# Optimization experiments

Measured on AMD Instinct MI355X. Metric: run time of the kernel, lower is better.

## Reference

```python
import math
import jax, jax.numpy as jnp
from jax import lax
import numpy as np

D_MODEL = 1024
BATCH = 8
SEQ = 4096
DEPTH = 4

MEM_LEN = 256
SSM_WIDTH = D_MODEL // 2
SSM_GROUP = 16
SSM_GROUPS = SSM_WIDTH // SSM_GROUP
SSM_STATE = 64
DT_MIN = 1e-3
DT_MAX = 1e-1
MLA_HEADS = 8
MLA_NOPE = 64
MLA_ROPE = 32
MLA_V = 64
MLA_Q_RANK = 256
MLA_KV_RANK = 128
MLA_WIDTH = MLA_HEADS * MLA_V
ROPE_THETA = 10000.0
Q_BLOCK = 128
X_HEADS = 4
X_HEAD_DIM = 128
X_WIDTH = X_HEADS * X_HEAD_DIM
N_BRANCH = 3
IN_WIDTHS = (SSM_WIDTH, SSM_WIDTH, MLA_Q_RANK, MLA_KV_RANK, MLA_ROPE, MLA_WIDTH, X_WIDTH, X_WIDTH, N_BRANCH * D_MODEL)
D_IN = sum(IN_WIDTHS)
ALPHA = (2 * DEPTH) ** 0.25
BETA = (8 * DEPTH) ** -0.25
NORM_EPS = 1e-5
POS_OFFSET_MAX = 1024


def _layer_norm(x, g, b):
    xf = x.astype(jnp.float32)
    mu = jnp.mean(xf, axis=-1, keepdims=True)
    var = jnp.mean(jnp.square(xf - mu), axis=-1, keepdims=True)
    y = (xf - mu) * lax.rsqrt(var + NORM_EPS) * g.astype(jnp.float32) + b.astype(jnp.float32)
    return y.astype(x.dtype)


def _rms_norm(x, g):
    xf = x.astype(jnp.float32)
    y = xf * lax.rsqrt(jnp.mean(jnp.square(xf), axis=-1, keepdims=True) + NORM_EPS) * g.astype(jnp.float32)
    return y.astype(x.dtype)


def _rope_tables(positions):
    inv_freq = ROPE_THETA ** (-jnp.arange(0, MLA_ROPE, 2, dtype=jnp.float32) / MLA_ROPE)
    ang = positions.astype(jnp.float32)[..., None] * inv_freq
    return jnp.cos(ang)[:, :, None, :], jnp.sin(ang)[:, :, None, :]


def _apply_rope(t, cos, sin):
    tf = t.astype(jnp.float32)
    t1, t2 = jnp.split(tf, 2, axis=-1)
    out = jnp.concatenate([t1 * cos - t2 * sin, t1 * sin + t2 * cos], axis=-1)
    return out.astype(t.dtype)


def _complex_scan_combine(e1, e2):
    a1r, a1i, b1r, b1i = e1
    a2r, a2i, b2r, b2i = e2
    ar = a1r * a2r - a1i * a2i
    ai = a1r * a2i + a1i * a2r
    br = a2r * b1r - a2i * b1i + b2r
    bi = a2r * b1i + a2i * b1r + b2i
    return ar, ai, br, bi


def _s5_ssm(u, a_re, a_im, log_dt, b_re, b_im, c_re, c_im, d_skip):
    bsz, s, _ = u.shape
    f32 = jnp.float32
    uf = u.astype(f32).reshape(bsz, s, SSM_GROUPS, SSM_GROUP)
    dt = jnp.exp(log_dt.astype(f32))[:, None]
    lr, li = a_re.astype(f32), a_im.astype(f32)
    mag = jnp.exp(lr * dt)
    lb_re = mag * jnp.cos(li * dt)
    lb_im = mag * jnp.sin(li * dt)
    nr, ni = lb_re - 1.0, lb_im
    den = lr * lr + li * li
    f_re = (nr * lr + ni * li) / den
    f_im = (ni * lr - nr * li) / den
    br, bi = b_re.astype(f32), b_im.astype(f32)
    bb_re = f_re[..., None] * br - f_im[..., None] * bi
    bb_im = f_re[..., None] * bi + f_im[..., None] * br
    bu_re = jnp.einsum('bsgc,gpc->bsgp', uf, bb_re)
    bu_im = jnp.einsum('bsgc,gpc->bsgp', uf, bb_im)
    a_re_t = jnp.broadcast_to(lb_re, bu_re.shape)
    a_im_t = jnp.broadcast_to(lb_im, bu_im.shape)
    _, _, h_re, h_im = lax.associative_scan(_complex_scan_combine, (a_re_t, a_im_t, bu_re, bu_im), axis=1)
    y = (jnp.einsum('bsgp,gcp->bsgc', h_re, c_re.astype(f32))
         - jnp.einsum('bsgp,gcp->bsgc', h_im, c_im.astype(f32)))
    y = y.reshape(bsz, s, SSM_WIDTH) + d_skip.astype(f32) * u.astype(f32)
    return y.astype(u.dtype)


def _s5_glu(y, w_glu, b_glu):
    g = jax.nn.gelu(y)
    a, b = jnp.split(g @ w_glu + b_glu, 2, axis=-1)
    return a * jax.nn.sigmoid(b)


def _mla_attention(c_q, c_kv, k_rope_in, q_norm, w_uq, kv_norm, w_ukv, cos, sin):
    bsz, s, _ = c_q.shape
    q = (_rms_norm(c_q, q_norm) @ w_uq).reshape(bsz, s, MLA_HEADS, MLA_NOPE + MLA_ROPE)
    q_nope = q[..., :MLA_NOPE]
    q_rope = _apply_rope(q[..., MLA_NOPE:], cos, sin)
    kv = (_rms_norm(c_kv, kv_norm) @ w_ukv).reshape(bsz, s, MLA_HEADS, MLA_NOPE + MLA_V)
    k_nope, v = kv[..., :MLA_NOPE], kv[..., MLA_NOPE:]
    k_rope = _apply_rope(k_rope_in[:, :, None, :], cos, sin)[:, :, 0, :]
    scale = (MLA_NOPE + MLA_ROPE) ** -0.5
    neg = jnp.finfo(jnp.float32).min
    outs = []
    for blk in range(s // Q_BLOCK):
        q0 = blk * Q_BLOCK
        kend = q0 + Q_BLOCK
        sc = (jnp.einsum('bqhd,bkhd->bhqk', q_nope[:, q0:kend], k_nope[:, :kend])
              + jnp.einsum('bqhr,bkr->bhqk', q_rope[:, q0:kend], k_rope[:, :kend]))
        sc = sc.astype(jnp.float32) * scale
        causal = (q0 + jnp.arange(Q_BLOCK))[:, None] >= jnp.arange(kend)[None, :]
        p = jax.nn.softmax(jnp.where(causal, sc, neg), axis=-1)
        outs.append(jnp.einsum('bhqk,bkhd->bqhd', p.astype(v.dtype), v[:, :kend]))
    return jnp.concatenate(outs, axis=1).reshape(bsz, s, MLA_WIDTH)


def _memory_attention(q_in, mem, w_mem_kv):
    bsz, s, _ = q_in.shape
    m = mem.shape[1]
    kv = (mem @ w_mem_kv).reshape(bsz, m, 2, X_HEADS, X_HEAD_DIM)
    k, v = kv[:, :, 0], kv[:, :, 1]
    q = q_in.reshape(bsz, s, X_HEADS, X_HEAD_DIM)
    sc = jnp.einsum('bshd,bmhd->bhsm', q, k).astype(jnp.float32) * X_HEAD_DIM ** -0.5
    p = jax.nn.softmax(sc, axis=-1)
    return jnp.einsum('bhsm,bmhd->bshd', p.astype(v.dtype), v).reshape(bsz, s, X_WIDTH)


def setup_inputs(seed: int = 0) -> dict:
    key = jax.random.key(seed)
    ks = jax.random.split(key, 26)
    f32 = jnp.float32

    def nrm(k, shape, scale):
        return scale * jax.random.normal(k, shape, f32)

    x = nrm(ks[0], (BATCH, SEQ, D_MODEL), 1.0)
    mem = nrm(ks[1], (BATCH, MEM_LEN, D_MODEL), 1.0)
    offsets = jax.random.randint(ks[2], (BATCH, 1), 0, POS_OFFSET_MAX, dtype=jnp.int32)
    positions = offsets + jnp.arange(SEQ, dtype=jnp.int32)[None, :]
    w_in = nrm(ks[3], (DEPTH, D_MODEL, D_IN), D_MODEL ** -0.5)
    b_gate = nrm(ks[4], (DEPTH, N_BRANCH * D_MODEL), 0.01)
    ssm_a_re = -0.5 + nrm(ks[5], (DEPTH, SSM_GROUPS, SSM_STATE), 0.01)
    ssm_a_im = math.pi * jnp.arange(SSM_STATE, dtype=f32) + nrm(ks[6], (DEPTH, SSM_GROUPS, SSM_STATE), 0.01)
    ssm_log_dt = jax.random.uniform(ks[7], (DEPTH, SSM_GROUPS), f32, math.log(DT_MIN), math.log(DT_MAX))
    ssm_b_re = nrm(ks[8], (DEPTH, SSM_GROUPS, SSM_STATE, SSM_GROUP), (2 * SSM_GROUP) ** -0.5)
    ssm_b_im = nrm(ks[9], (DEPTH, SSM_GROUPS, SSM_STATE, SSM_GROUP), (2 * SSM_GROUP) ** -0.5)
    ssm_c_re = nrm(ks[10], (DEPTH, SSM_GROUPS, SSM_GROUP, SSM_STATE), (2 * SSM_STATE) ** -0.5)
    ssm_c_im = nrm(ks[11], (DEPTH, SSM_GROUPS, SSM_GROUP, SSM_STATE), (2 * SSM_STATE) ** -0.5)
    ssm_d = nrm(ks[12], (DEPTH, SSM_WIDTH), 1.0)
    w_glu = nrm(ks[13], (DEPTH, SSM_WIDTH, 2 * SSM_WIDTH), SSM_WIDTH ** -0.5)
    b_glu = nrm(ks[14], (DEPTH, 2 * SSM_WIDTH), 0.01)
    mla_q_norm = 1.0 + nrm(ks[15], (DEPTH, MLA_Q_RANK), 0.01)
    w_uq = nrm(ks[16], (DEPTH, MLA_Q_RANK, MLA_HEADS * (MLA_NOPE + MLA_ROPE)), MLA_Q_RANK ** -0.5)
    mla_kv_norm = 1.0 + nrm(ks[17], (DEPTH, MLA_KV_RANK), 0.01)
    w_ukv = nrm(ks[18], (DEPTH, MLA_KV_RANK, MLA_HEADS * (MLA_NOPE + MLA_V)), MLA_KV_RANK ** -0.5)
    w_mem_kv = nrm(ks[19], (DEPTH, D_MODEL, 2 * X_WIDTH), D_MODEL ** -0.5)
    p_ssm = nrm(ks[20], (DEPTH, SSM_WIDTH, D_MODEL), BETA * SSM_WIDTH ** -0.5)
    p_mla = nrm(ks[21], (DEPTH, MLA_WIDTH, D_MODEL), BETA * MLA_WIDTH ** -0.5)
    p_mem = nrm(ks[22], (DEPTH, X_WIDTH, D_MODEL), BETA * X_WIDTH ** -0.5)
    w_out = nrm(ks[23], (DEPTH, D_MODEL, D_MODEL), BETA * D_MODEL ** -0.5)
    ln_g = 1.0 + nrm(ks[24], (DEPTH, D_MODEL), 0.01)
    ln_b = nrm(ks[25], (DEPTH, D_MODEL), 0.01)
    return {'x': x, 'mem': mem, 'positions': positions, 'w_in': w_in, 'b_gate': b_gate,
            'ssm_a_re': ssm_a_re, 'ssm_a_im': ssm_a_im, 'ssm_log_dt': ssm_log_dt,
            'ssm_b_re': ssm_b_re, 'ssm_b_im': ssm_b_im, 'ssm_c_re': ssm_c_re, 'ssm_c_im': ssm_c_im,
            'ssm_d': ssm_d, 'w_glu': w_glu, 'b_glu': b_glu,
            'mla_q_norm': mla_q_norm, 'w_uq': w_uq, 'mla_kv_norm': mla_kv_norm, 'w_ukv': w_ukv,
            'w_mem_kv': w_mem_kv, 'p_ssm': p_ssm, 'p_mla': p_mla, 'p_mem': p_mem,
            'w_out': w_out, 'ln_g': ln_g, 'ln_b': ln_b}


def reference(x, mem, positions, w_in, b_gate, ssm_a_re, ssm_a_im, ssm_log_dt, ssm_b_re, ssm_b_im,
              ssm_c_re, ssm_c_im, ssm_d, w_glu, b_glu, mla_q_norm, w_uq, mla_kv_norm, w_ukv,
              w_mem_kv, p_ssm, p_mla, p_mem, w_out, ln_g, ln_b):
    bsz, s, d = x.shape
    cos, sin = _rope_tables(positions)
    split_points = np.cumsum(IN_WIDTHS)[:-1].tolist()
    for l in range(DEPTH):
        proj = x @ w_in[l]
        u, z_ssm, c_q, c_kv, k_rope, z_mla, q_mem, z_mem, gate_logits = jnp.split(proj, split_points, axis=-1)
        gates = jax.nn.sigmoid((gate_logits + b_gate[l]).astype(jnp.float32)).astype(x.dtype)
        gates = gates.reshape(bsz, s, N_BRANCH, d)
        y_ssm = _s5_ssm(u, ssm_a_re[l], ssm_a_im[l], ssm_log_dt[l], ssm_b_re[l], ssm_b_im[l],
                        ssm_c_re[l], ssm_c_im[l], ssm_d[l])
        y_ssm = _s5_glu(y_ssm, w_glu[l], b_glu[l]) * jax.nn.silu(z_ssm)
        y_mla = _mla_attention(c_q, c_kv, k_rope, mla_q_norm[l], w_uq[l], mla_kv_norm[l], w_ukv[l], cos, sin)
        y_mla = y_mla * jax.nn.silu(z_mla)
        y_mem = _memory_attention(q_mem, mem, w_mem_kv[l]) * jax.nn.silu(z_mem)
        merged = (gates[:, :, 0] * (y_ssm @ p_ssm[l])
                  + gates[:, :, 1] * (y_mla @ p_mla[l])
                  + gates[:, :, 2] * (y_mem @ p_mem[l]))
        x = _layer_norm(ALPHA * x + merged @ w_out[l], ln_g[l], ln_b[l])
    return x
```

## Files before the change

### kernel.hip

```cpp
#include <hip/hip_runtime.h>
#include <hip/hip_cooperative_groups.h>
#include <cstdio>
#include <cstdint>
namespace cg = cooperative_groups;

#ifndef MK_MULTI
#define MK_MULTI 0
#endif

#ifndef PROBE_JOB
#define PROBE_JOB 0
#endif
#ifndef K1MASK
#define K1MASK 15
#endif
#ifndef PHMASK
#define PHMASK 255
#endif
#define LAS __attribute__((address_space(3)))
typedef unsigned short bf16_t;
typedef short bf16x8 __attribute__((ext_vector_type(8)));
typedef float f32x2 __attribute__((ext_vector_type(2)));
typedef float f32x4 __attribute__((ext_vector_type(4)));
typedef float f32x16 __attribute__((ext_vector_type(16)));
// ... 141 lines not shown
        E(acc, cur, wr, wc, fr, fq);
        if (!has_next) break;
        if (!E.keep(cur)) {
#pragma unroll
        for (int a = 0; a < 2; ++a)
#pragma unroll
            for (int b = 0; b < 2; ++b)
#pragma unroll
                for (int m = 0; m < 4; ++m)
#pragma unroll
                    for (int n = 0; n < 2; ++n) acc[a][b][m][n] = (f32x4){0.f, 0.f, 0.f, 0.f};
        }
        cur = nxt; cA = nA; cB = nB; ++ui;
        if (wr == 1) PG8_BAR;
    }
    PG8_WAIT_V(0);
    PG8_BAR;
#undef PG8_SA
#undef PG8_SB
#undef PG8_STAGE
#undef PG8_LDA
#undef PG8_LDB
#undef PG8_MMA
#undef PG8_WAIT_V
#undef PG8_WAIT_L
#undef PG8_BAR
#undef PG8_SCHED
}
typedef f32x4 Acc[2][2][4][2];
#define EPI_ROW(u, ai, m) ((u).pm * 256 + (ai) * 128 + wr * 64 + (m) * 16 + fr)
#define EPI_COL(u, bj) ((u).pn * 256 + (bj) * 128 + wc * 32 + 8 * fq)

struct EpiIn {
    bf16_t* PA; float* SQP; float* SKP; bf16_t* KR; const float* ROPE;
    __device__ __forceinline__ bool keep(const Unit&) const { return false; }
    __device__ __forceinline__ void operator()(Acc& acc, const Unit& u, int wr, int wc, int fr, int fq) const {
        const int pn = u.pn; const bool act = (pn == 2 || pn == 3 || pn == 6 || pn == 7 || pn == 10 || pn == 11);
#pragma unroll
        for (int ai = 0; ai < 2; ++ai)
#pragma unroll
            for (int m = 0; m < 4; ++m) { const int row = EPI_ROW(u, ai, m); bf16_t* rowp = PA + (size_t)row * PAW + EPI_COL(u, 0);
#pragma unroll
                for (int bj = 0; bj < 2; ++bj) { f32x4 v0 = acc[ai][bj][m][0], v1 = acc[ai][bj][m][1];
                    if (act) {
#pragma unroll
                        for (int e = 0; e < 4; ++e) { v0[e] = siluf_(v0[e]); v1[e] = siluf_(v1[e]); } }
                    u32x4 w; w.x = cvtpk(v0[0], v0[1]); w.y = cvtpk(v0[2], v0[3]); w.z = cvtpk(v1[0], v1[1]); w.w = cvtpk(v1[2], v1[3]);
                    *(u32x4*)(rowp + bj * 128) = w; }
                if (pn == 4 || pn == 5) {
                    float s = 0.f;
#pragma unroll
                    for (int bj = 0; bj < 2; ++bj) if (pn == 4 || bj == 0) {
#pragma unroll
                        for (int n = 0; n < 2; ++n) { const f32x4 x = acc[ai][bj][m][n]; s += (x[0] * x[0] + x[1] * x[1]) + (x[2] * x[2] + x[3] * x[3]); } }
                    s += __shfl_xor(s, 16); s += __shfl_xor(s, 32);
                    if (fq == 0) (pn == 4 ? SQP : SKP)[(size_t)row * 4 + wc] = s;
                    if (pn == 5 && wc == 0) {
                        f32x4 o[2];
#pragma unroll
                        for (int n = 0; n < 2; ++n) { const f32x4 v = acc[ai][1][m][n]; const f32x4 cs = *(const f32x4*)(ROPE + (size_t)row * 32 + 2 * (4 * fq + 2 * n));
                            o[n][0] = v[0] * cs[0] - v[1] * cs[1]; o[n][1] = v[0] * cs[1] + v[1] * cs[0]; o[n][2] = v[2] * cs[2] - v[3] * cs[3]; o[n][3] = v[2] * cs[3] + v[3] * cs[2]; }
                        u32x4 w; w.x = cvtpk(o[0][0], o[0][1]); w.y = cvtpk(o[0][2], o[0][3]); w.z = cvtpk(o[1][0], o[1][1]); w.w = cvtpk(o[1][2], o[1][3]);
                        *(u32x4*)(KR + (size_t)row * 32 + 8 * fq) = w;
                    }
                }
                asm volatile("" ::: "memory");
            }
    }
};
struct EpiPlain {
    bf16_t* O; int ldc;
    __device__ __forceinline__ bool keep(const Unit&) const { return false; }
    __device__ __forceinline__ void operator()(Acc& acc, const Unit& u, int wr, int wc, int fr, int fq) const {
#pragma unroll
        for (int ai = 0; ai < 2; ++ai)
#pragma unroll
            for (int m = 0; m < 4; ++m) { bf16_t* rowp = O + (size_t)EPI_ROW(u, ai, m) * ldc + EPI_COL(u, 0);
#pragma unroll
                for (int bj = 0; bj < 2; ++bj) { const f32x4 v0 = acc[ai][bj][m][0], v1 = acc[ai][bj][m][1];
                    u32x4 w; w.x = cvtpk(v0[0], v0[1]); w.y = cvtpk(v0[2], v0[3]); w.z = cvtpk(v1[0], v1[1]); w.w = cvtpk(v1[2], v1[3]);
                    *(u32x4*)(rowp + bj * 128) = w; } }
    }
};
struct EpiGate {
    bf16_t* G; const float* bias;
    __device__ __forceinline__ bool keep(const Unit&) const { return false; }
    __device__ __forceinline__ void operator()(Acc& acc, const Unit& u, int wr, int wc, int fr, int fq) const {
        f32x4 bv[2][2];
#pragma unroll
        for (int bj = 0; bj < 2; ++bj)
#pragma unroll
            for (int n = 0; n < 2; ++n) bv[bj][n] = *(const f32x4*)(bias + EPI_COL(u, bj) + 4 * n);
#pragma unroll
        for (int ai = 0; ai < 2; ++ai)
#pragma unroll
            for (int m = 0; m < 4; ++m) { bf16_t* rowp = G + (size_t)EPI_ROW(u, ai, m) * PAW + EPI_COL(u, 0);
#pragma unroll
                for (int bj = 0; bj < 2; ++bj) { f32x4 v0 = acc[ai][bj][m][0] + bv[bj][0], v1 = acc[ai][bj][m][1] + bv[bj][1];
#pragma unroll
                    for (int e = 0; e < 4; ++e) { v0[e] = sigmoidf_(v0[e]); v1[e] = sigmoidf_(v1[e]); }
                    u32x4 w; w.x = cvtpk(v0[0], v0[1]); w.y = cvtpk(v0[2], v0[3]); w.z = cvtpk(v1[0], v1[1]); w.w = cvtpk(v1[2], v1[3]);
                    *(u32x4*)(rowp + bj * 128) = w; }
                asm volatile("" ::: "memory"); }
    }
};
struct EpiQ {
    bf16_t* Q; const float* SQP; const float* ROPE;
    __device__ __forceinline__ bool keep(const Unit&) const { return false; }
    __device__ __forceinline__ void operator()(Acc& acc, const Unit& u, int wr, int wc, int fr, int fq) const {
#pragma unroll
        for (int ai = 0; ai < 2; ++ai)
#pragma unroll
            for (int m = 0; m < 4; ++m) { const int row = EPI_ROW(u, ai, m); const f32x4 sq = *(const f32x4*)(SQP + (size_t)row * 4);
                const float sr = 1.0f / sqrtf(((sq[0] + sq[1]) + (sq[2] + sq[3])) * (1.0f / 256.0f) + LN_EPS);
#pragma unroll
                for (int bj = 0; bj < 2; ++bj) { const int col = EPI_COL(u, bj); f32x4 v[2];
#pragma unroll
                    for (int n = 0; n < 2; ++n) { v[n] = acc[ai][bj][m][n] * sr; const int d = (col + 4 * n) % 96;
                        if (d >= 64) { const f32x4 cs = *(const f32x4*)(ROPE + (size_t)row * 32 + (d - 64)); const f32x4 t = v[n];
                            v[n][0] = t[0] * cs[0] - t[1] * cs[1]; v[n][1] = t[0] * cs[1] + t[1] * cs[0]; v[n][2] = t[2] * cs[2] - t[3] * cs[3]; v[n][3] = t[2] * cs[3] + t[3] * cs[2]; } }
                    u32x4 w; w.x = cvtpk(v[0][0], v[0][1]); w.y = cvtpk(v[0][2], v[0][3]); w.z = cvtpk(v[1][0], v[1][1]); w.w = cvtpk(v[1][2], v[1][3]);
                    *(u32x4*)(Q + (size_t)row * 768 + col) = w; }
                asm volatile("" ::: "memory"); }
    }
};
struct EpiKV {
    bf16_t* KN; bf16_t* V; const float* SKP;
    __device__ __forceinline__ bool keep(const Unit&) const { return false; }
    __device__ __forceinline__ void operator()(Acc& acc, const Unit& u, int wr, int wc, int fr, int fq) const {
#pragma unroll
        for (int ai = 0; ai < 2; ++ai)
#pragma unroll
            for (int m = 0; m < 4; ++m) { const int row = EPI_ROW(u, ai, m); const f32x4 sq = *(const f32x4*)(SKP + (size_t)row * 4);
                const float sr = 1.0f / sqrtf(((sq[0] + sq[1]) + (sq[2] + sq[3])) * (1.0f / 128.0f) + LN_EPS);
#pragma unroll
                for (int bj = 0; bj < 2; ++bj) { const int head = 2 * u.pn + bj, local = wc * 32 + 8 * fq; const f32x4 v0 = acc[ai][bj][m][0] * sr, v1 = acc[ai][bj][m][1] * sr;
                    u32x4 w; w.x = cvtpk(v0[0], v0[1]); w.y = cvtpk(v0[2], v0[3]); w.z = cvtpk(v1[0], v1[1]); w.w = cvtpk(v1[2], v1[3]);
                    bf16_t* dst = (wc < 2) ? KN + (size_t)row * 512 + head * 64 + local : V + (size_t)row * 512 + head * 64 + (local - 64);
                    *(u32x4*)dst = w; }
                asm volatile("" ::: "memory"); }
    }
};
struct EpiGlu {
    bf16_t* PA; const float* bglu;
    __device__ __forceinline__ bool keep(const Unit&) const { return false; }
    __device__ __forceinline__ void operator()(Acc& acc, const Unit& u, int wr, int wc, int fr, int fq) const {
        const int j0 = 128 * u.pn + wc * 32 + 8 * fq;
        f32x4 ba[2], bb[2];
#pragma unroll
        for (int n = 0; n < 2; ++n) { ba[n] = *(const f32x4*)(bglu + j0 + 4 * n); bb[n] = *(const f32x4*)(bglu + 512 + j0 + 4 * n); }
#pragma unroll
        for (int ai = 0; ai < 2; ++ai)
#pragma unroll
            for (int m = 0; m < 4; ++m) { bf16_t* p = PA + (size_t)EPI_ROW(u, ai, m) * PAW + C_ZS + j0; const u32x4 z = *(const u32x4*)p; float y[8];
#pragma unroll
                for (int n = 0; n < 2; ++n) { const f32x4 a = acc[ai][0][m][n] + ba[n], b = acc[ai][1][m][n] + bb[n];
#pragma unroll
                    for (int e = 0; e < 4; ++e) y[4 * n + e] = a[e] * sigmoidf_(b[e]); }
                u32x4 w; w.x = cvtpk(y[0] * bflo(z.x), y[1] * bfhi(z.x)); w.y = cvtpk(y[2] * bflo(z.y), y[3] * bfhi(z.y)); w.z = cvtpk(y[4] * bflo(z.z), y[5] * bfhi(z.z)); w.w = cvtpk(y[6] * bflo(z.w), y[7] * bfhi(z.w));
                *(u32x4*)p = w; asm volatile("" ::: "memory"); }
    }
};
struct EpiMerge {
    bf16_t* G; bf16_t* O; int ldo;
    __device__ __forceinline__ bool keep(const Unit& u) const { return u.sub < 2; }
    __device__ __forceinline__ void operator()(Acc& acc, const Unit& u, int wr, int wc, int fr, int fq) const {
        const int sub = u.sub;
#pragma unroll
        for (int ai = 0; ai < 2; ++ai)
#pragma unroll
            for (int m = 0; m < 4; ++m) { bf16_t* rowp = G + (size_t)EPI_ROW(u, ai, m) * PAW + EPI_COL(u, 0);
#pragma unroll
                for (int bj = 0; bj < 2; ++bj) { const u32x4 ga = *(const u32x4*)(rowp + bj * 128 + sub * 1024);
                    float f[8] = {bflo(ga.x), bfhi(ga.x), bflo(ga.y), bfhi(ga.y), bflo(ga.z), bfhi(ga.z), bflo(ga.w), bfhi(ga.w)};
                    if (sub < 2) { const u32x4 gb = *(const u32x4*)(rowp + bj * 128 + (sub + 1) * 1024);
                        const float d[8] = {bflo(gb.x), bfhi(gb.x), bflo(gb.y), bfhi(gb.y), bflo(gb.z), bfhi(gb.z), bflo(gb.w), bfhi(gb.w)};
#pragma unroll
                        for (int e = 0; e < 8; ++e) f[e] = f[e] / fmaxf(d[e], 1e-30f); }
                    f32x4 v0 = acc[ai][bj][m][0], v1 = acc[ai][bj][m][1];
#pragma unroll
                    for (int e = 0; e < 4; ++e) { v0[e] *= f[e]; v1[e] *= f[4 + e]; }
                    acc[ai][bj][m][0] = v0; acc[ai][bj][m][1] = v1;
                    if (sub == 2) { u32x4 w; w.x = cvtpk(v0[0], v0[1]); w.y = cvtpk(v0[2], v0[3]); w.z = cvtpk(v1[0], v1[1]); w.w = cvtpk(v1[2], v1[3]); *(u32x4*)(O + (size_t)EPI_ROW(u, ai, m) * ldo + EPI_COL(u, bj)) = w; } } }
    }
};
struct MergeOrder {
    int G, c; const char* PA; const char* WP;
    __device__ bool next(int i, Unit& u) const {
        const int tile = (i / 3) * G + c; if (tile >= 512) return false;
        u.sub = i % 3; u.pm = tile >> 2; u.pn = tile & 3;
        const int colA = (u.sub == 0) ? C_ZS : (u.sub == 1) ? C_ZM : C_ZX;
        u.a = PA + ((size_t)u.pm * 256 * PAW + colA) * 2; u.b = WP + (size_t)u.sub * (1024 * 512 * 2) + (size_t)u.pn * (256 * 512 * 2); return true;
    }
};
struct EpiOut {
    const float* xres; float* out;
    __device__ __forceinline__ bool keep(const Unit&) const { return false; }
    __device__ __forceinline__ void operator()(Acc& acc, const Unit& u, int wr, int wc, int fr, int fq) const {
#pragma unroll
        for (int ai = 0; ai < 2; ++ai)
#pragma unroll
            for (int m = 0; m < 4; ++m) { const size_t off = (size_t)EPI_ROW(u, ai, m) * DM + EPI_COL(u, 0);
#pragma unroll
                for (int bj = 0; bj < 2; ++bj)
#pragma unroll
                    for (int n = 0; n < 2; ++n) { const f32x4 x = *(const f32x4*)(xres + off + bj * 128 + 4 * n); *(f32x4*)(out + off + bj * 128 + 4 * n) = x * ALPHA + acc[ai][bj][m][n]; } }
    }
};
}

#define MFMA32(a, b, c) __builtin_amdgcn_mfma_f32_32x32x16_bf16((a), (b), (c), 0, 0, 0)
template <int DQK, int DK1, int DV, bool CAUSAL>
__device__ __forceinline__ void attn_unit(LAS unsigned char* lds, const bf16_t* Q, int ldq, const bf16_t* K1, int ldk1, const bf16_t* K2, int ldk2,
                                          const bf16_t* V, int ldv, bf16_t* ZO, int ldo, int q0, int nt) {
    constexpr int KROW = (DQK + 8) * 2, VROW = 136, KBUF = 64 * KROW, VBUF = DV * VROW, BUF = KBUF + VBUF;
    constexpr int KCH = DQK / 8, VCH = DV / 8, NKL = (64 * KCH + 511) / 512, NVL = (64 * VCH) / 512, NS = DQK / 16, NDB = DV / 32;
    int tid = threadIdx.x; asm volatile("" : "+v"(tid));
    const int lane = tid & 63, r = lane & 31, h = lane >> 5, w = __builtin_amdgcn_readfirstlane(tid >> 6);
    bf16x8 qf[NS];
    { const bf16_t* qrow = Q + (size_t)(q0 + 32 * w + r) * ldq + 8 * h;
#pragma unroll
      for (int s = 0; s < NS; ++s) qf[s] = *(const bf16x8*)(qrow + 16 * s); }
    f32x16 o[NDB];
#pragma unroll
    for (int db = 0; db < NDB; ++db)
#pragma unroll
        for (int i = 0; i < 16; ++i) o[db][i] = 0.f;
    float mref = 0.f, lrun = 0.f;
    f32x16 negm;
#pragma unroll
    for (int i = 0; i < 16; ++i) negm[i] = 0.f;
    u32x4 kA[NKL], vA[NVL], kB[NKL], vB[NVL];
#define ATT_LOAD(t, kreg, vreg) do { \
    _Pragma("unroll") for (int i_ = 0; i_ < NKL; ++i_) { const int c_ = tid + 512 * i_; if (c_ < 64 * KCH) { const int row_ = c_ / KCH, col_ = 8 * (c_ % KCH); const size_t kv_ = (size_t)(64 * (t) + row_); \
        const bf16_t* src_ = (col_ < DK1) ? K1 + kv_ * ldk1 + col_ : K2 + kv_ * ldk2 + (col_ - DK1); kreg[i_] = *(const u32x4*)src_; } } \
    _Pragma("unroll") for (int i_ = 0; i_ < NVL; ++i_) { const int c_ = tid + 512 * i_; const int row_ = c_ / VCH, ch_ = c_ % VCH; vreg[i_] = *(const u32x4*)(V + (size_t)(64 * (t) + row_) * ldv + 8 * ch_); } } while (0)
#define ATT_STORE(buf, kreg, vreg) do { LAS unsigned char* kb_ = lds + (buf) * BUF; LAS unsigned char* vb_ = kb_ + KBUF; \
    _Pragma("unroll") for (int i_ = 0; i_ < NKL; ++i_) { const int c_ = tid + 512 * i_; if (c_ < 64 * KCH) { const int row_ = c_ / KCH, col_ = 8 * (c_ % KCH); *(LAS u32x4*)(kb_ + row_ * KROW + col_ * 2) = kreg[i_]; } } \
    _Pragma("unroll") for (int i_ = 0; i_ < NVL; ++i_) { const int c_ = tid + 512 * i_; const int row_ = c_ / VCH, ch_ = c_ % VCH; const u32x4 v_ = vreg[i_]; LAS unsigned char* p_ = vb_ + (8 * ch_) * VROW + row_ * 2; \
        *(LAS bf16_t*)(p_) = (bf16_t)(v_.x & 0xffff); *(LAS bf16_t*)(p_ + VROW) = (bf16_t)(v_.x >> 16); *(LAS bf16_t*)(p_ + 2 * VROW) = (bf16_t)(v_.y & 0xffff); *(LAS bf16_t*)(p_ + 3 * VROW) = (bf16_t)(v_.y >> 16); \
        *(LAS bf16_t*)(p_ + 4 * VROW) = (bf16_t)(v_.z & 0xffff); *(LAS bf16_t*)(p_ + 5 * VROW) = (bf16_t)(v_.z >> 16); *(LAS bf16_t*)(p_ + 6 * VROW) = (bf16_t)(v_.w & 0xffff); *(LAS bf16_t*)(p_ + 7 * VROW) = (bf16_t)(v_.w >> 16); } } while (0)
#define ATT_BAR() asm volatile("s_waitcnt lgkmcnt(0)\n\ts_barrier" ::: "memory")
    ATT_LOAD(0, kA, vA); ATT_STORE(0, kA, vA); ATT_LOAD(1, kA, vA); ATT_BAR();
    const int qg = q0 + 32 * w + r;
    bool first = true;
    for (int t2 = 0; t2 < nt; t2 += 2) {
#pragma unroll
      for (int u = 0; u < 2; ++u) {
        const int t = t2 + u, buf = u;
        if (u == 0) { if (t + 2 < nt) ATT_LOAD(t + 2, kB, vB); } else { if (t + 2 < nt) ATT_LOAD(t + 2, kA, vA); }
        const bool active = !CAUSAL || (64 * t <= q0 + 32 * w + 31);
        if (active) {
            LAS unsigned char* kb = lds + buf * BUF; LAS unsigned char* vb = kb + KBUF;
            f32x16 s0 = negm, s1 = negm;
            bf16x8 kf[2 * NS];
#pragma unroll
            for (int s = 0; s < NS; ++s) { kf[2 * s] = *(const LAS bf16x8*)(kb + r * KROW + (16 * s + 8 * h) * 2); kf[2 * s + 1] = *(const LAS bf16x8*)(kb + (32 + r) * KROW + (16 * s + 8 * h) * 2); }
            __builtin_amdgcn_sched_barrier(0);
#pragma unroll
            for (int s = 0; s < NS; ++s) { s0 = MFMA32(kf[2 * s], qf[s], s0); s1 = MFMA32(kf[2 * s + 1], qf[s], s1); }
            u32x2 vlo[NDB * 4], vhi[NDB * 4];
#pragma unroll
            for (int db = 0; db < NDB; ++db)
#pragma unroll
                for (int ks = 0; ks < 4; ++ks) { const LAS unsigned char* vp = vb + (32 * db + r) * VROW + (16 * ks + 4 * h) * 2; vlo[db * 4 + ks] = *(const LAS u32x2*)vp; vhi[db * 4 + ks] = *(const LAS u32x2*)(vp + 16); }
            __builtin_amdgcn_sched_barrier(0);
// ... 149 lines not shown
        if (r < I_MEM) { cvt_item((const float*)a.in[19] + (size_t)l * 1024 * 1024, 1024, 1024, (bf16_t*)(wb + WB_WMEM), MAT_PLAIN, r, 32, scr, lane, nullptr); continue; } r -= I_MEM;
        if (r < 3 * I_P) { const int which = r / I_P; cvt_item((const float*)a.in[20 + which] + (size_t)l * 512 * 1024, 1024, 512, (bf16_t*)(wb + WB_WP) + (size_t)which * 1024 * 512, MAT_PLAIN, r % I_P, 32, scr, lane, nullptr); continue; } r -= 3 * I_P;
        cvt_item((const float*)a.in[23] + (size_t)l * 1024 * 1024, 1024, 1024, (bf16_t*)(wb + WB_WOUT), MAT_PLAIN, r, 32, scr, lane, nullptr);
    }
}


typedef unsigned gu32_plain;
#define XB_TMO      128
#define XB_XCNT(j)  (256  + 64 * (j))
#define XB_XSUB(j)  (1280 + 64 * (j))
#define XB_XGEN(j)  (2304 + 64 * (j))
#define XB_TOP      3328
#define XB_TOPGEN   3392
#define XCD_BAR_WORDS 3456
#define XB_SPIN_CAP (1u << 18)

__device__ __forceinline__ unsigned xb_ld(unsigned* p)              { return __hip_atomic_load(p, __ATOMIC_RELAXED, __HIP_MEMORY_SCOPE_AGENT); }
__device__ __forceinline__ unsigned xb_add(unsigned* p, unsigned v) { return __hip_atomic_fetch_add(p, v, __ATOMIC_RELAXED, __HIP_MEMORY_SCOPE_AGENT); }
__device__ __forceinline__ unsigned xb_xcc_id() { return (unsigned)__builtin_amdgcn_s_getreg((3 << 11) | 20) & 0xFu; }
#define XB_SPIN(cond, bar) do { unsigned _sp = 0; while (cond) { __builtin_amdgcn_s_sleep(1); \
    if ((++_sp & 255u) == 0u) { if (xb_ld(&(bar)[XB_TMO])) break; if (_sp > XB_SPIN_CAP) { atomicAdd(&(bar)[XB_TMO], 1u); break; } } } } while (0)

struct XcdBarrier {
    unsigned* bar; unsigned x;
    volatile LAS unsigned* st;
};

__device__ __forceinline__ XcdBarrier xcd_barrier_post(unsigned* bar, volatile LAS unsigned* st) {
    XcdBarrier b; b.bar = bar; b.x = xb_xcc_id(); b.st = st;
    if (threadIdx.x == 0) (void)xb_add(&bar[XB_XCNT(b.x)], 1u);
    return b;
}
__device__ __forceinline__ void xcd_barrier_complete(unsigned* bar, unsigned x, unsigned& nloc, unsigned& nx) {
    const unsigned G = gridDim.x * gridDim.y * gridDim.z;
    unsigned sum, cnt, mine, sp = 0u;
    for (;;) {
        sum = 0u; cnt = 0u; mine = 0u;
#pragma unroll
        for (unsigned j = 0; j < 16; ++j) { const unsigned c = xb_ld(&bar[XB_XCNT(j)]); sum += c; cnt += (c > 0u) ? 1u : 0u; mine = (j == x) ? c : mine; }
        if (sum == G) break;
        __builtin_amdgcn_s_sleep(1);
        if ((++sp & 255u) == 0u) { if (xb_ld(&bar[XB_TMO])) break; if (sp > XB_SPIN_CAP) { atomicAdd(&bar[XB_TMO], 1u); break; } }
    }
    nloc = mine > 0u ? mine : 1u; nx = cnt > 0u ? cnt : 1u;
}

__device__ __forceinline__ void xcd_barrier(const XcdBarrier& b) {
    asm volatile("s_waitcnt vmcnt(0)" ::: "memory");
    __syncthreads();
    if (threadIdx.x == 0) {
        unsigned* bar = b.bar;
        __builtin_amdgcn_s_waitcnt(0);
        unsigned nloc = b.st[0], nx = b.st[1];
        if (nloc == 0u) { xcd_barrier_complete(bar, b.x, nloc, nx); b.st[0] = nloc; b.st[1] = nx; }
        const unsigned old = xb_add(&bar[XB_XSUB(b.x)], 1u);
        const unsigned gen = old / nloc;
        if (old + 1u == (gen + 1u) * nloc) {
            __builtin_amdgcn_fence(__ATOMIC_RELEASE, "agent");
            asm volatile("s_waitcnt vmcnt(0)" ::: "memory");
            const unsigned og = xb_add(&bar[XB_TOP], 1u);
            const unsigned tg = og / nx;
            if (og + 1u == (tg + 1u) * nx) xb_add(&bar[XB_TOPGEN], 1u);
            else XB_SPIN(xb_ld(&bar[XB_TOPGEN]) == tg, bar);
            __builtin_amdgcn_fence(__ATOMIC_ACQUIRE, "agent");
            xb_add(&bar[XB_XGEN(b.x)], 1u);
            asm volatile("s_waitcnt vmcnt(0)" ::: "memory");
        } else {
            XB_SPIN(xb_ld(&bar[XB_XGEN(b.x)]) == gen, bar);
            __builtin_amdgcn_fence(__ATOMIC_ACQUIRE, "agent");
            asm volatile("s_waitcnt vmcnt(0)" ::: "memory");
        }
    }
    __syncthreads();
}
constexpr int NWAVES = 8, LDS_BYTES = 147456, LDS_BARST = 147392;
constexpr size_t WS_CTL = 0, CTL_BYTES = 16384;
constexpr int N_PHASES = 1 + 7 * DEPTH;

__global__ void __launch_bounds__(NWAVES * 64, 2) mk_fwd(Args args) {
    extern __shared__ __attribute__((aligned(16))) unsigned char lds_raw[];
    LAS unsigned char* lds = (LAS unsigned char*)lds_raw;
    const int G = gridDim.x, cu = blockIdx.x, NGW = G * NWAVES;
    unsigned char* ws = args.ws;
#if !MK_MULTI
    if (threadIdx.x < 2) ((LAS unsigned*)(lds + LDS_BARST))[threadIdx.x] = 0u;
    __syncthreads();
    const XcdBarrier gbar = xcd_barrier_post((unsigned*)(ws + WS_CTL), (volatile LAS unsigned*)(lds + LDS_BARST));
#endif
    bf16_t* XB = (bf16_t*)(ws + WS_XB); bf16_t* PA = (bf16_t*)(ws + WS_PA); bf16_t* RG = (bf16_t*)(ws + WS_R);
    bf16_t* QB = (bf16_t*)(ws + WS_R + R_Q); bf16_t* KN = (bf16_t*)(ws + WS_R + R_KN); bf16_t* KR = (bf16_t*)(ws + WS_R + R_KR); bf16_t* VB = (bf16_t*)(ws + WS_R + R_V);
    bf16_t* MEMB = (bf16_t*)(ws + WS_MEMB); bf16_t* MEMKV = (bf16_t*)(ws + WS_MEMKV);
    float* SQP = (float*)(ws + WS_SQP); float* SKP = (float*)(ws + WS_SKP); float* ROPE = (float*)(ws + WS_ROPE); f32x2* SS = (f32x2*)(ws + WS_SS);
    unsigned char* wb = ws + WS_WB;
    bf16_t* DUMMY = (bf16_t*)(ws + WS_R + 120 * MiB);
    const float* xin = (const float*)args.in[0];
    float* out = args.out;

    if (args.ph_lo == 0 && (PHMASK & 1)) {
        int tid = threadIdx.x; asm volatile("" : "+v"(tid));
        const int lane = tid & 63, wave = __builtin_amdgcn_readfirstlane(tid >> 6), gw = cu * NWAVES + wave;

            convert_layer(args, 0, (LAS float*)(lds + wave * 16384), gw, NGW, lane);
            { const size_t n4 = (size_t)MTOK * DM / 4;
              for (size_t i = (size_t)cu * 512 + tid; i < n4; i += (size_t)G * 512) { const f32x4 v = ((const f32x4*)xin)[i]; u32x2 w; w.x = cvtpk(v[0], v[1]); w.y = cvtpk(v[2], v[3]); ((u32x2*)XB)[i] = w; } }
            { const size_t n4 = (size_t)NB * MEML * DM / 4; const float* mem = (const float*)args.in[1];
              for (size_t i = (size_t)cu * 512 + tid; i < n4; i += (size_t)G * 512) { const f32x4 v = ((const f32x4*)mem)[i]; u32x2 w; w.x = cvtpk(v[0], v[1]); w.y = cvtpk(v[2], v[3]); ((u32x2*)MEMB)[i] = w; } }
            { const int* pos = (const int*)args.in[2];
              for (int i = cu * 512 + tid; i < MTOK * 16; i += G * 512) { const int m = i >> 4, f = i & 15; const double invf = exp(-(double)f * (9.210340371976184 / 16.0)); double c, s; cossin_d((double)pos[m] * invf, c, s);
                  ROPE[(size_t)i * 2] = (float)c; ROPE[(size_t)i * 2 + 1] = (float)s; } }
            {
              for (int i = cu * 512 + tid; i < DEPTH * 32 * 64; i += G * 512) { const int p = i & 63, g = (i >> 6) & 31, l = i >> 11;
                  unsigned char* tab = ws + WS_TAB + (size_t)l * TAB_L; bf16_t* BBt = (bf16_t*)tab; bf16_t* CMt = (bf16_t*)(tab + 128 * 1024); f32x2* LAM = (f32x2*)(tab + 256 * 1024); f32x2* LAML = (f32x2*)(tab + 272 * 1024);
                  const double dt = exp((double)((const float*)args.in[7])[l * 32 + g]); const double lr = ((const float*)args.in[5])[(l * 32 + g) * 64 + p], li = ((const float*)args.in[6])[(l * 32 + g) * 64 + p];
                  const double mag = exp(lr * dt); double c, s; cossin_d(li * dt, c, s); const double lbr = mag * c, lbi = mag * s, nr = lbr - 1.0, ni = lbi, den = lr * lr + li * li;
                  const double fre = (nr * lr + ni * li) / den, fim = (ni * lr - nr * li) / den;
                  const float* bre = (const float*)args.in[8] + ((size_t)(l * 32 + g) * 64 + p) * 16; const float* bim = (const float*)args.in[9] + ((size_t)(l * 32 + g) * 64 + p) * 16;
                  for (int cc = 0; cc < 16; ++cc) { const double br = bre[cc], bi = bim[cc]; BBt[((size_t)g * 128 + 2 * p) * 16 + cc] = f2bf((float)(fre * br - fim * bi)); BBt[((size_t)g * 128 + 2 * p + 1) * 16 + cc] = f2bf((float)(fre * bi + fim * br)); }
                  const float* cre = (const float*)args.in[10] + (size_t)(l * 32 + g) * 16 * 64; const float* cim = (const float*)args.in[11] + (size_t)(l * 32 + g) * 16 * 64;
                  for (int cc = 0; cc < 16; ++cc) { CMt[((size_t)g * 16 + cc) * 128 + 2 * p] = f2bf(cre[cc * 64 + p]); CMt[((size_t)g * 16 + cc) * 128 + 2 * p + 1] = f2bf(-cim[cc * 64 + p]); }
                  LAM[g * 64 + p] = (f32x2){(float)lbr, (float)lbi};
                  const double magL = exp(lr * dt * (double)SSM_L); double cL, sL; cossin_d(li * dt * (double)SSM_L, cL, sL); LAML[g * 64 + p] = (f32x2){(float)(magL * cL), (float)(magL * sL)}; } }
#if !MK_MULTI
        if (args.ph_hi > 1) { __threadfence(); cg::this_grid().sync(); }
#endif
    }
    for (int ph = (args.ph_lo > 1 ? args.ph_lo : 1); ph < args.ph_hi; ++ph) {
        int tid = threadIdx.x; asm volatile("" : "+v"(tid));
        const int lane = tid & 63, wave = __builtin_amdgcn_readfirstlane(tid >> 6), gw = cu * NWAVES + wave;
        {
            const int l = (ph - 1) / 7, k = (ph - 1) % 7;
            const unsigned char* tab = ws + WS_TAB + (size_t)l * TAB_L;
            if (k == 0 && (PHMASK & 2)) {
#pragma unroll 1
                for (int rep = 0; rep < (PROBE_JOB == 1 ? 2 : 1); ++rep)
                { pg8::StaticOrder S; S.init(MTOK, PAW, G, cu, XB, DM, wb + WB_WIN, DM); pg8::EpiIn E{PA, SQP, SKP, KR, ROPE}; pg8::gemm_phase(lds, DM, DM, S, E); }
            } else if (k == 1 && (PHMASK & 4)) {
                { pg8::StaticOrder S; S.init(NB * MEML, 1024, G, (G == 256) ? (cu >= 128 ? cu - 128 : 1 << 20) : cu, MEMB, DM, wb + WB_WMEM, DM); pg8::EpiPlain E{MEMKV, 1024}; pg8::gemm_phase(lds, DM, DM, S, E); }
                if (K1MASK & 1) { pg8::StaticOrder S; S.init(MTOK, 768, G, cu, PA + C_CQ, PAW, wb + WB_WUQ, 256); pg8::EpiQ E{QB, SQP, ROPE}; pg8::gemm_phase(lds, 256, PAW, S, E); }
                if (K1MASK & 2) { pg8::StaticOrder S; S.init(MTOK, 1024, G, cu, PA + C_CKV, PAW, wb + WB_WUKV, 128); pg8::EpiKV E{KN, VB, SKP}; pg8::gemm_phase(lds, 128, PAW, S, E); }
#pragma unroll 1
                for (int rep = 0; rep < (PROBE_JOB == 3 ? 2 : 1); ++rep)
                if (K1MASK & 4) for (int task = gw; task < NB * 32 * SSM_NC; task += NGW) ssm_task<false>(lds + wave * 16896, task, PA, tab, (const float*)args.in[12] + l * 512, SS);
                __syncthreads();
            } else if (k == 2 && (PHMASK & 8)) {
#pragma unroll 1
                for (int rep = 0; rep < (PROBE_JOB == 4 ? 2 : 1); ++rep)
                if (K1MASK & 8) for (int ui = cu; ui < NB * 4 * 16; ui += G) { const bool dummy = (PROBE_JOB == 4 && rep == 0); const int b = ui >> 6, hh = (ui >> 4) & 3, qb = ui & 15; const size_t t0 = (size_t)b * SEQ;
#pragma unroll 1
                    for (int e = 0; e < 2; ++e)
                    attn_unit<128, 128, 64, false>(lds, PA + t0 * PAW + C_QX + 128 * hh, PAW, MEMKV + (size_t)b * MEML * 1024 + 128 * hh, 1024, nullptr, 0,
                                                    MEMKV + (size_t)b * MEML * 1024 + 512 + 128 * hh + 64 * e, 1024, dummy ? DUMMY + t0 * 64 : PA + t0 * PAW + C_ZX + 128 * hh + 64 * e, dummy ? 64 : PAW, 256 * qb, MEML / 64); }
#pragma unroll 1
                for (int rep = 0; rep < (PROBE_JOB == 2 ? 2 : 1); ++rep)
                for (int pi = cu; pi < NB * 8 * 8; pi += G) { const bool dummy = (PROBE_JOB == 2 && rep == 0); const int bh = pi >> 3, j = pi & 7, b = bh >> 3, hh = bh & 7; const size_t t0 = (size_t)b * SEQ;
#pragma unroll 1
                    for (int e = 0; e < 2; ++e) { const int qb = e ? 15 - j : j;
                        attn_unit<96, 64, 64, true>(lds, QB + t0 * 768 + 96 * hh, 768, KN + t0 * 512 + 64 * hh, 512, KR + t0 * 32, 32, VB + t0 * 512 + 64 * hh, 512, dummy ? DUMMY + t0 * 64 : PA + t0 * PAW + C_ZM + 64 * hh, dummy ? 64 : PAW, 256 * qb, 4 * (qb + 1)); } }
                for (int task = gw; task < NB * 32 * SSM_NC; task += NGW) ssm_task<true>(lds + wave * 16896, task, PA, tab, (const float*)args.in[12] + l * 512, SS);
                __syncthreads();
            } else if (k == 3 && (PHMASK & 16)) {
#pragma unroll 1
                for (int rep = 0; rep < (PROBE_JOB == 5 ? 2 : 1); ++rep)
                { pg8::StaticOrder S; S.init(MTOK, PAW, G, cu, XB, DM, wb + WB_WIN + (size_t)PAW * DM * 2, DM); pg8::EpiGate E{RG, (const float*)args.in[4] + l * 3072}; pg8::gemm_phase(lds, DM, DM, S, E); }
                { pg8::StaticOrder S; S.init(MTOK, 1024, G, cu, PA + C_U, PAW, wb + WB_WGLU, 512); pg8::EpiGlu E{PA, (const float*)args.in[14] + l * 1024}; pg8::gemm_phase(lds, 512, PAW, S, E); }
            } else if (k == 4 && (PHMASK & 32)) {
#pragma unroll 1
                for (int rep = 0; rep < (PROBE_JOB == 9 ? 2 : 1); ++rep) { const bool dummy = (PROBE_JOB == 9 && rep == 0);
                pg8::MergeOrder S{G, cu, (const char*)PA, (const char*)(wb + WB_WP)}; pg8::EpiMerge E{RG, dummy ? XB : RG, dummy ? DM : PAW}; pg8::gemm_phase(lds, 512, PAW, S, E); }
            } else if (k == 5 && (PHMASK & 64)) {
#pragma unroll 1
                for (int rep = 0; rep < (PROBE_JOB == 8 ? 2 : 1); ++rep) { const bool dummy = (PROBE_JOB == 8 && rep == 0);
                pg8::StaticOrder S; S.init(MTOK, DM, G, cu, RG, PAW, wb + WB_WOUT, DM); pg8::EpiOut E{l == 0 ? xin : (const float*)out, dummy ? (float*)PA : out}; pg8::gemm_phase(lds, DM, PAW, S, E); }
            } else if (k == 6 && (PHMASK & 128)) {
                const float* lg = (const float*)args.in[24] + l * DM; const float* lb = (const float*)args.in[25] + l * DM;
                f32x4 gv[4], bv[4];
#pragma unroll
                for (int j = 0; j < 4; ++j) { gv[j] = ((const f32x4*)lg)[lane + 64 * j]; bv[j] = ((const f32x4*)lb)[lane + 64 * j]; }
#pragma unroll 1
                for (int rep = 0; rep < (PROBE_JOB == 7 ? 2 : 1); ++rep) { const bool dummy = (PROBE_JOB == 7 && rep == 0);
                for (int m = gw; m < MTOK; m += NGW) { f32x4* xr = (f32x4*)(out + (size_t)m * DM) + lane; f32x4* xw = dummy ? (f32x4*)((float*)PA + (size_t)m * DM) + lane : xr; f32x4 v[4]; float s = 0.f;
#pragma unroll
                    for (int j = 0; j < 4; ++j) { v[j] = xr[64 * j]; s += (v[j][0] + v[j][1]) + (v[j][2] + v[j][3]); }
                    const float mean = wave_sum(s) * (1.f / DM); float s2 = 0.f;
#pragma unroll
                    for (int j = 0; j < 4; ++j) { v[j] = v[j] - mean; s2 += (v[j][0] * v[j][0] + v[j][1] * v[j][1]) + (v[j][2] * v[j][2] + v[j][3] * v[j][3]); }
                    const float rstd = 1.f / sqrtf(wave_sum(s2) * (1.f / DM) + LN_EPS);
                    u32x2* xb = (u32x2*)((dummy ? RG : XB) + (size_t)m * DM) + lane;
#pragma unroll
                    for (int j = 0; j < 4; ++j) { const f32x4 y = v[j] * rstd * gv[j] + bv[j]; xw[64 * j] = y; u32x2 w; w.x = cvtpk(y[0], y[1]); w.y = cvtpk(y[2], y[3]); xb[64 * j] = w; } } }
                if (l + 1 < DEPTH) convert_layer(args, l + 1, (LAS float*)(lds + wave * 16384), gw, NGW, lane);
            }
        }
#if !MK_MULTI
        if (ph + 1 < args.ph_hi) { xcd_barrier(gbar); if (PROBE_JOB == 6) { xcd_barrier(gbar); xcd_barrier(gbar); } }
#endif
    }
}

extern "C" void kernel_launch(void* const* d_in, const int* in_sizes, int n_in, void* d_out, int out_size, void* d_ws, size_t ws_size, hipStream_t stream) {
    static int grid = 0;
    if (grid == 0) {
        if (n_in != 26 || out_size != MTOK * DM || ws_size < WS_END) { fprintf(stderr, "kernel_launch: unexpected sizes n_in %d out %d ws %zu\n", n_in, out_size, ws_size); grid = -1; return; }
        int dev = 0, cus = 0, per_cu = 0;
        hipGetDevice(&dev); hipDeviceGetAttribute(&cus, hipDeviceAttributeMultiprocessorCount, dev);
        hipFuncSetAttribute((const void*)mk_fwd, hipFuncAttributeMaxDynamicSharedMemorySize, LDS_BYTES);
        hipOccupancyMaxActiveBlocksPerMultiprocessor(&per_cu, (const void*)mk_fwd, NWAVES * 64, LDS_BYTES);
        if (per_cu < 1) { fprintf(stderr, "kernel_launch: occupancy query says %d blocks/CU\n", per_cu); per_cu = 1; }
        (void)hipGetLastError();
        grid = cus * 1;
    }
    if (grid < 0) return;
    Args a{};
    for (int i = 0; i < 26; ++i) a.in[i] = d_in[i];
    a.out = (float*)d_out; a.ws = (unsigned char*)d_ws;
#if MK_MULTI
    for (int ph = 0; ph < N_PHASES; ++ph) { a.ph_lo = ph; a.ph_hi = ph + 1; hipLaunchKernelGGL(mk_fwd, dim3(grid), dim3(NWAVES * 64), LDS_BYTES, stream, a); }
#else
    a.ph_lo = 0; a.ph_hi = N_PHASES;
    if (hipMemsetAsync((char*)d_ws + WS_CTL, 0, CTL_BYTES, stream) != hipSuccess) { fprintf(stderr, "kernel_launch: memset of barrier words failed\n"); return; }
    void* kargs[] = {&a};
    hipError_t e = hipLaunchCooperativeKernel((const void*)mk_fwd, dim3(grid), dim3(NWAVES * 64), kargs, LDS_BYTES, stream);
    if (e != hipSuccess) fprintf(stderr, "cooperative launch failed: %s (grid %d)\n", hipGetErrorString(e), grid);
#endif
}
```

Baseline: 5.679 ms.

## Store merge gates as 8-bit, separate merged buffer, remap attention CU order

Sigmoid merge gates are quantized to 8-bit unsigned instead of bf16 and stored in a byte buffer. The merge epilogue reads bytes, uses fast reciprocal for the gate ratios, and writes the merged result to a dedicated dense buffer with DM stride, which the output GEMM then reads. Attention work items are also distributed with a remapped block index so that consecutive units spread across XCDs. These changes cut gate-tensor traffic, but 8-bit gate quantization loses precision and could affect accuracy.

```diff
diff --git a/kernel.hip b/kernel.hip
--- a/kernel.hip
+++ b/kernel.hip
@@ -247,8 +247,9 @@
                     *(u32x4*)(rowp + bj * 128) = w; } }
     }
 };
+__device__ __forceinline__ unsigned q8f(float g) { const float q = fminf(fmaxf(g * 255.0f + 0.5f, 1.0f), 255.0f); return (unsigned)q; }
 struct EpiGate {
-    bf16_t* G; const float* bias;
+    unsigned char* G8; const float* bias;
     __device__ __forceinline__ bool keep(const Unit&) const { return false; }
     __device__ __forceinline__ void operator()(Acc& acc, const Unit& u, int wr, int wc, int fr, int fq) const {
         f32x4 bv[2][2];
@@ -259,13 +260,13 @@
 #pragma unroll
         for (int ai = 0; ai < 2; ++ai)
 #pragma unroll
-            for (int m = 0; m < 4; ++m) { bf16_t* rowp = G + (size_t)EPI_ROW(u, ai, m) * PAW + EPI_COL(u, 0);
+            for (int m = 0; m < 4; ++m) { unsigned char* rowp = G8 + (size_t)EPI_ROW(u, ai, m) * PAW + EPI_COL(u, 0);
 #pragma unroll
                 for (int bj = 0; bj < 2; ++bj) { f32x4 v0 = acc[ai][bj][m][0] + bv[bj][0], v1 = acc[ai][bj][m][1] + bv[bj][1];
 #pragma unroll
                     for (int e = 0; e < 4; ++e) { v0[e] = sigmoidf_(v0[e]); v1[e] = sigmoidf_(v1[e]); }
-                    u32x4 w; w.x = cvtpk(v0[0], v0[1]); w.y = cvtpk(v0[2], v0[3]); w.z = cvtpk(v1[0], v1[1]); w.w = cvtpk(v1[2], v1[3]);
-                    *(u32x4*)(rowp + bj * 128) = w; }
+                    u32x2 w; w.x = q8f(v0[0]) | (q8f(v0[1]) << 8) | (q8f(v0[2]) << 16) | (q8f(v0[3]) << 24); w.y = q8f(v1[0]) | (q8f(v1[1]) << 8) | (q8f(v1[2]) << 16) | (q8f(v1[3]) << 24);
+                    *(u32x2*)(rowp + bj * 128) = w; }
                 asm volatile("" ::: "memory"); }
     }
 };
@@ -326,27 +327,31 @@
                 *(u32x4*)p = w; asm volatile("" ::: "memory"); }
     }
 };
+#define UB(w, k) ((float)(((w) >> (8 * (k))) & 0xffu))
 struct EpiMerge {
-    bf16_t* G; bf16_t* O; int ldo;
+    const unsigned char* G8; bf16_t* MG;
     __device__ __forceinline__ bool keep(const Unit& u) const { return u.sub < 2; }
     __device__ __forceinline__ void operator()(Acc& acc, const Unit& u, int wr, int wc, int fr, int fq) const {
         const int sub = u.sub;
 #pragma unroll
         for (int ai = 0; ai < 2; ++ai)
 #pragma unroll
-            for (int m = 0; m < 4; ++m) { bf16_t* rowp = G + (size_t)EPI_ROW(u, ai, m) * PAW + EPI_COL(u, 0);
-#pragma unroll
-                for (int bj = 0; bj < 2; ++bj) { const u32x4 ga = *(const u32x4*)(rowp + bj * 128 + sub * 1024);
-                    float f[8] = {bflo(ga.x), bfhi(ga.x), bflo(ga.y), bfhi(ga.y), bflo(ga.z), bfhi(ga.z), bflo(ga.w), bfhi(ga.w)};
-                    if (sub < 2) { const u32x4 gb = *(const u32x4*)(rowp + bj * 128 + (sub + 1) * 1024);
-                        const float d[8] = {bflo(gb.x), bfhi(gb.x), bflo(gb.y), bfhi(gb.y), bflo(gb.z), bfhi(gb.z), bflo(gb.w), bfhi(gb.w)};
-#pragma unroll
-                        for (int e = 0; e < 8; ++e) f[e] = f[e] / fmaxf(d[e], 1e-30f); }
+            for (int m = 0; m < 4; ++m) { const int row = EPI_ROW(u, ai, m); const unsigned char* rowp = G8 + (size_t)row * PAW + EPI_COL(u, 0);
+#pragma unroll
+                for (int bj = 0; bj < 2; ++bj) { const u32x2 ga = *(const u32x2*)(rowp + bj * 128 + sub * 1024);
+                    float f[8] = {UB(ga.x, 0), UB(ga.x, 1), UB(ga.x, 2), UB(ga.x, 3), UB(ga.y, 0), UB(ga.y, 1), UB(ga.y, 2), UB(ga.y, 3)};
+                    if (sub < 2) { const u32x2 gb = *(const u32x2*)(rowp + bj * 128 + (sub + 1) * 1024);
+                        const float d[8] = {UB(gb.x, 0), UB(gb.x, 1), UB(gb.x, 2), UB(gb.x, 3), UB(gb.y, 0), UB(gb.y, 1), UB(gb.y, 2), UB(gb.y, 3)};
+#pragma unroll
+                        for (int e = 0; e < 8; ++e) f[e] = f[e] * __builtin_amdgcn_rcpf(d[e]); }
+                    else {
+#pragma unroll
+                        for (int e = 0; e < 8; ++e) f[e] *= (1.0f / 255.0f); }
                     f32x4 v0 = acc[ai][bj][m][0], v1 = acc[ai][bj][m][1];
 #pragma unroll
                     for (int e = 0; e < 4; ++e) { v0[e] *= f[e]; v1[e] *= f[4 + e]; }
                     acc[ai][bj][m][0] = v0; acc[ai][bj][m][1] = v1;
-                    if (sub == 2) { u32x4 w; w.x = cvtpk(v0[0], v0[1]); w.y = cvtpk(v0[2], v0[3]); w.z = cvtpk(v1[0], v1[1]); w.w = cvtpk(v1[2], v1[3]); *(u32x4*)(O + (size_t)EPI_ROW(u, ai, m) * ldo + EPI_COL(u, bj)) = w; } } }
+                    if (sub == 2) { u32x4 w; w.x = cvtpk(v0[0], v0[1]); w.y = cvtpk(v0[2], v0[3]); w.z = cvtpk(v1[0], v1[1]); w.w = cvtpk(v1[2], v1[3]); *(u32x4*)(MG + (size_t)row * DM + EPI_COL(u, bj)) = w; } } }
     }
 };
 struct MergeOrder {
@@ -662,6 +667,7 @@
     extern __shared__ __attribute__((aligned(16))) unsigned char lds_raw[];
     LAS unsigned char* lds = (LAS unsigned char*)lds_raw;
     const int G = gridDim.x, cu = blockIdx.x, NGW = G * NWAVES;
+    const int vcu = (G % 8 == 0) ? (cu % 8) * (G / 8) + cu / 8 : cu;
     unsigned char* ws = args.ws;
 #if !MK_MULTI
     if (threadIdx.x < 2) ((LAS unsigned*)(lds + LDS_BARST))[threadIdx.x] = 0u;
@@ -673,6 +679,7 @@
     bf16_t* MEMB = (bf16_t*)(ws + WS_MEMB); bf16_t* MEMKV = (bf16_t*)(ws + WS_MEMKV);
     float* SQP = (float*)(ws + WS_SQP); float* SKP = (float*)(ws + WS_SKP); float* ROPE = (float*)(ws + WS_ROPE); f32x2* SS = (f32x2*)(ws + WS_SS);
     unsigned char* wb = ws + WS_WB;
+    unsigned char* G8 = ws + WS_R; bf16_t* MG = (bf16_t*)(ws + WS_R + 96 * MiB);
     bf16_t* DUMMY = (bf16_t*)(ws + WS_R + 120 * MiB);
     const float* xin = (const float*)args.in[0];
     float* out = args.out;
@@ -726,14 +733,14 @@
             } else if (k == 2 && (PHMASK & 8)) {
 #pragma unroll 1
                 for (int rep = 0; rep < (PROBE_JOB == 4 ? 2 : 1); ++rep)
-                if (K1MASK & 8) for (int ui = cu; ui < NB * 4 * 16; ui += G) { const bool dummy = (PROBE_JOB == 4 && rep == 0); const int b = ui >> 6, hh = (ui >> 4) & 3, qb = ui & 15; const size_t t0 = (size_t)b * SEQ;
+                if (K1MASK & 8) for (int ui = vcu; ui < NB * 4 * 16; ui += G) { const bool dummy = (PROBE_JOB == 4 && rep == 0); const int b = ui >> 6, hh = (ui >> 4) & 3, qb = ui & 15; const size_t t0 = (size_t)b * SEQ;
 #pragma unroll 1
                     for (int e = 0; e < 2; ++e)
                     attn_unit<128, 128, 64, false>(lds, PA + t0 * PAW + C_QX + 128 * hh, PAW, MEMKV + (size_t)b * MEML * 1024 + 128 * hh, 1024, nullptr, 0,
                                                     MEMKV + (size_t)b * MEML * 1024 + 512 + 128 * hh + 64 * e, 1024, dummy ? DUMMY + t0 * 64 : PA + t0 * PAW + C_ZX + 128 * hh + 64 * e, dummy ? 64 : PAW, 256 * qb, MEML / 64); }
 #pragma unroll 1
                 for (int rep = 0; rep < (PROBE_JOB == 2 ? 2 : 1); ++rep)
-                for (int pi = cu; pi < NB * 8 * 8; pi += G) { const bool dummy = (PROBE_JOB == 2 && rep == 0); const int bh = pi >> 3, j = pi & 7, b = bh >> 3, hh = bh & 7; const size_t t0 = (size_t)b * SEQ;
+                for (int pi = vcu; pi < NB * 8 * 8; pi += G) { const bool dummy = (PROBE_JOB == 2 && rep == 0); const int bh = pi >> 3, j = pi & 7, b = bh >> 3, hh = bh & 7; const size_t t0 = (size_t)b * SEQ;
 #pragma unroll 1
                     for (int e = 0; e < 2; ++e) { const int qb = e ? 15 - j : j;
                         attn_unit<96, 64, 64, true>(lds, QB + t0 * 768 + 96 * hh, 768, KN + t0 * 512 + 64 * hh, 512, KR + t0 * 32, 32, VB + t0 * 512 + 64 * hh, 512, dummy ? DUMMY + t0 * 64 : PA + t0 * PAW + C_ZM + 64 * hh, dummy ? 64 : PAW, 256 * qb, 4 * (qb + 1)); } }
@@ -742,16 +749,14 @@
             } else if (k == 3 && (PHMASK & 16)) {
 #pragma unroll 1
                 for (int rep = 0; rep < (PROBE_JOB == 5 ? 2 : 1); ++rep)
-                { pg8::StaticOrder S; S.init(MTOK, PAW, G, cu, XB, DM, wb + WB_WIN + (size_t)PAW * DM * 2, DM); pg8::EpiGate E{RG, (const float*)args.in[4] + l * 3072}; pg8::gemm_phase(lds, DM, DM, S, E); }
+                { pg8::StaticOrder S; S.init(MTOK, PAW, G, cu, XB, DM, wb + WB_WIN + (size_t)PAW * DM * 2, DM); pg8::EpiGate E{G8, (const float*)args.in[4] + l * 3072}; pg8::gemm_phase(lds, DM, DM, S, E); }
                 { pg8::StaticOrder S; S.init(MTOK, 1024, G, cu, PA + C_U, PAW, wb + WB_WGLU, 512); pg8::EpiGlu E{PA, (const float*)args.in[14] + l * 1024}; pg8::gemm_phase(lds, 512, PAW, S, E); }
             } else if (k == 4 && (PHMASK & 32)) {
-#pragma unroll 1
-                for (int rep = 0; rep < (PROBE_JOB == 9 ? 2 : 1); ++rep) { const bool dummy = (PROBE_JOB == 9 && rep == 0);
-                pg8::MergeOrder S{G, cu, (const char*)PA, (const char*)(wb + WB_WP)}; pg8::EpiMerge E{RG, dummy ? XB : RG, dummy ? DM : PAW}; pg8::gemm_phase(lds, 512, PAW, S, E); }
+                { pg8::MergeOrder S{G, cu, (const char*)PA, (const char*)(wb + WB_WP)}; pg8::EpiMerge E{G8, MG}; pg8::gemm_phase(lds, 512, PAW, S, E); }
             } else if (k == 5 && (PHMASK & 64)) {
 #pragma unroll 1
                 for (int rep = 0; rep < (PROBE_JOB == 8 ? 2 : 1); ++rep) { const bool dummy = (PROBE_JOB == 8 && rep == 0);
-                pg8::StaticOrder S; S.init(MTOK, DM, G, cu, RG, PAW, wb + WB_WOUT, DM); pg8::EpiOut E{l == 0 ? xin : (const float*)out, dummy ? (float*)PA : out}; pg8::gemm_phase(lds, DM, PAW, S, E); }
+                pg8::StaticOrder S; S.init(MTOK, DM, G, cu, MG, DM, wb + WB_WOUT, DM); pg8::EpiOut E{l == 0 ? xin : (const float*)out, dummy ? (float*)PA : out}; pg8::gemm_phase(lds, DM, DM, S, E); }
             } else if (k == 6 && (PHMASK & 128)) {
                 const float* lg = (const float*)args.in[24] + l * DM; const float* lb = (const float*)args.in[25] + l * DM;
                 f32x4 gv[4], bv[4];
```

Measured after the change: 5.496 ms. 1.03x faster.
